# Kernel optimization log

Hardware: AMD Instinct MI355X
Metric: run time of the kernel (lower is better)

The kernel has to match this reference:

```python
import math
import jax, jax.numpy as jnp
from jax import lax

D_MODEL = 1024
BATCH = 32
SEQ = 256
DEPTH = 2
DEC_BATCH = 2
DEC_SEQ = 2048
PAST_LEN = 512

GRID_W = 64
N_AH_LAYERS = (DEPTH + 1) // 2
N_ML_LAYERS = DEPTH // 2
A_HEADS = 4
A_KV_HEADS = 2
A_GROUP = A_HEADS // A_KV_HEADS
A_HEAD_DIM = 128
A_Q = A_HEADS * A_HEAD_DIM
A_KV = A_KV_HEADS * A_HEAD_DIM
Q_BLOCK = 128
ROPE_THETA = 10000.0
HY_CH = D_MODEL // 2
HY_BANDS = 8
HY_EMB = 1 + 2 * HY_BANDS
HY_W = 64
HY_TARGET = 1e-2
HY_FAST_PCT = 0.3
HY_SLOW_PCT = 1.5
HY_MAX_DECAY = math.log(HY_TARGET) / HY_FAST_PCT
HY_MIN_DECAY = math.log(HY_TARGET) / HY_SLOW_PCT
AH_IN = A_Q + 2 * A_KV + 3 * HY_CH
AH_OUT = A_Q + HY_CH
ML_HEADS = 8
ML_HEAD_DIM = D_MODEL // ML_HEADS
ML_W = ML_HEADS * ML_HEAD_DIM
ML_IN = 4 * ML_W + 4 * ML_HEADS
ML_CHUNK = 64
D_FF = 2816
NORM_EPS = 1e-6
NEG_BIG = -1e30


def rms_norm(x, g):
    xf = x.astype(jnp.float32)
    y = xf * lax.rsqrt(jnp.mean(xf * xf, axis=-1, keepdims=True) + NORM_EPS)
    return (y * g.astype(jnp.float32)).astype(x.dtype)


def modulate(x, g, shift, scale):
    return rms_norm(x, g) * (1.0 + scale) + shift


def dwconv3(x, w, b):
    L = x.shape[1]
    xp = jnp.pad(x, ((0, 0), (1, 1), (0, 0)))
    return xp[:, :L] * w[0] + xp[:, 1:L + 1] * w[1] + xp[:, 2:] * w[2] + b


def axial_rope(L):
    rows = L // GRID_W
    row = jnp.repeat(jnp.arange(rows, dtype=jnp.float32), GRID_W)
    col = jnp.tile(jnp.arange(GRID_W, dtype=jnp.float32), rows)
    n_freq = A_HEAD_DIM // 4
    inv = ROPE_THETA ** (-jnp.arange(n_freq, dtype=jnp.float32) / n_freq)
    ang = jnp.concatenate([row[:, None] * inv, col[:, None] * inv], axis=-1)
    return jnp.cos(ang), jnp.sin(ang)


def apply_rope(x, cos, sin):
    half = x.shape[-1] // 2
    xf = x.astype(jnp.float32)
    x1, x2 = xf[..., :half], xf[..., half:]
    c, s = cos[None, :, None, :], sin[None, :, None, :]
    return jnp.concatenate([x1 * c - x2 * s, x1 * s + x2 * c], axis=-1).astype(x.dtype)


def block_attention(q, k, v):
    B, Lq = q.shape[0], q.shape[1]
    nb = Lq // Q_BLOCK
    qb = q.astype(jnp.float32).reshape(B, nb, Q_BLOCK, A_KV_HEADS, A_GROUP, A_HEAD_DIM)
    qb = jnp.moveaxis(qb, 1, 0)
    kf, vf = k.astype(jnp.float32), v.astype(jnp.float32)
    scale = A_HEAD_DIM ** -0.5

    def one_block(qi):
        s = jnp.einsum('bqkgd,bskd->bkgqs', qi, kf) * scale
        p = jax.nn.softmax(s, axis=-1)
        return jnp.einsum('bkgqs,bskd->bqkgd', p, vf)

    o = lax.map(one_block, qb)
    return jnp.moveaxis(o, 0, 1).reshape(B, Lq, A_Q).astype(q.dtype)


def hyena_filters(L, w1, b1, w2, b2, w3, b3, sin_freq):
    t = jnp.linspace(0.0, 1.0, L, dtype=jnp.float32)
    bands = jnp.arange(1, HY_BANDS + 1, dtype=jnp.float32)
    ang = 2.0 * jnp.pi * t[:, None] * bands
    z = jnp.concatenate([t[:, None], jnp.cos(ang), jnp.sin(ang)], axis=-1)
    h = jnp.sin(sin_freq[0] * (z @ w1 + b1))
    h = jnp.sin(sin_freq[1] * (h @ w2 + b2))
    filt = (h @ w3 + b3).astype(jnp.float32)
    deltas = jnp.abs(jnp.linspace(HY_MIN_DECAY, HY_MAX_DECAY, HY_CH, dtype=jnp.float32))
    window = jnp.exp(-t[:, None] * deltas)
    filt = filt.reshape(L, 2, HY_CH) * window[:, None, :]
    return filt[:, 0], filt[:, 1]


def long_conv(v, h):
    L = v.shape[1]
    n = 2 * L
    V = jnp.fft.rfft(v, n=n, axis=1)
    Hf = jnp.fft.rfft(h, n=n, axis=0)
    return jnp.fft.irfft(V * Hf[None], n=n, axis=1)[:, :L]


def hyena_mixer(u, conv_w, conv_b, w1, b1, w2, b2, w3, b3, sin_freq, skip):
    L = u.shape[1]
    uc = dwconv3(u, conv_w, conv_b)
    x0, x1, v = uc[..., :HY_CH], uc[..., HY_CH:2 * HY_CH], uc[..., 2 * HY_CH:]
    v = (v * x1).astype(jnp.float32)
    h_f, h_b = hyena_filters(L, w1, b1, w2, b2, w3, b3, sin_freq)
    y = long_conv(v, h_f) + jnp.flip(long_conv(jnp.flip(v, axis=1), h_b), axis=1) + skip * v
    return (y * x0).astype(u.dtype)


def attn_hyena_mixer(x, lat, w_in, w_out, q_norm, k_norm, hy):
    B, L, _ = x.shape
    proj = x @ w_in
    q = rms_norm(proj[..., :A_Q].reshape(B, L, A_HEADS, A_HEAD_DIM), q_norm)
    k = rms_norm(proj[..., A_Q:A_Q + A_KV].reshape(B, L, A_KV_HEADS, A_HEAD_DIM), k_norm)
    v = proj[..., A_Q + A_KV:A_Q + 2 * A_KV].reshape(B, L, A_KV_HEADS, A_HEAD_DIM)
    u = proj[..., A_Q + 2 * A_KV:]
    if lat is None:
        k_all, v_all = k, v
    else:
        (cos, sin), ctx_k, ctx_v = lat
        q = apply_rope(q, cos, sin)
        k_all = jnp.concatenate([apply_rope(k, cos, sin), ctx_k.astype(k.dtype)], axis=1)
        v_all = jnp.concatenate([v, ctx_v.astype(v.dtype)], axis=1)
    attn = block_attention(q, k_all, v_all)
    hyo = hyena_mixer(u, *hy)
    out = jnp.concatenate([attn, hyo], axis=-1) @ w_out
    return out, k, v


def mlstm_chunked(q, k, v, ig, fg, C0, n0, m0):
    B, H, L, dh = q.shape
    nc = L // ML_CHUNK

    def chunks(a):
        return jnp.moveaxis(a.reshape(B, H, nc, ML_CHUNK, *a.shape[3:]), 2, 0)

    lower = jnp.tril(jnp.ones((ML_CHUNK, ML_CHUNK), dtype=bool))

    def step(carry, inp):
        C, n, m = carry
        qc, kc, vc, ic, lfc = inp
        b = jnp.cumsum(lfc, axis=-1)
        dmat = jnp.where(lower, b[..., :, None] - b[..., None, :] + ic[..., None, :], NEG_BIG)
        inter = b + m[..., None]
        mt = jnp.maximum(inter, jnp.max(dmat, axis=-1))
        w_intra = jnp.exp(dmat - mt[..., None])
        w_inter = jnp.exp(inter - mt)
        s = jnp.einsum('bhtd,bhsd->bhts', qc, kc) * w_intra
        num = w_inter[..., None] * jnp.einsum('bhvk,bhtk->bhtv', C, qc) + jnp.einsum('bhts,bhsv->bhtv', s, vc)
        den = w_inter * jnp.einsum('bhk,bhtk->bht', n, qc) + jnp.sum(s, axis=-1)
        h = num / jnp.maximum(jnp.abs(den), jnp.exp(-mt))[..., None]
        m_new = mt[..., -1]
        w_state = jnp.exp(b[..., -1] + m - m_new)
        w_tok = jnp.exp(b[..., -1:] - b + ic - m_new[..., None])
        C_new = w_state[..., None, None] * C + jnp.einsum('bhs,bhsv,bhsk->bhvk', w_tok, vc, kc)
        n_new = w_state[..., None] * n + jnp.einsum('bhs,bhsk->bhk', w_tok, kc)
        return (C_new, n_new, m_new), h

    (C, n, m), h = lax.scan(step, (C0, n0, m0),
                            (chunks(q), chunks(k), chunks(v), chunks(ig), chunks(jax.nn.log_sigmoid(fg))))
    h = jnp.moveaxis(h, 0, 2).reshape(B, H, L, dh)
    return h, (C, n, m)


def mlstm_mixer(x, C0, n0, m0, w_in, b_gates, conv_w, conv_b, head_norm, w_out):
    B, L, _ = x.shape
    proj = x @ w_in
    qk = jax.nn.silu(dwconv3(proj[..., :2 * ML_W], conv_w, conv_b))
    v = proj[..., 2 * ML_W:3 * ML_W]
    o = proj[..., 3 * ML_W:4 * ML_W]
    gates = (proj[..., 4 * ML_W:] + b_gates).astype(jnp.float32)
    gates = gates.reshape(B, L, 4, ML_HEADS).transpose(2, 0, 3, 1)

    def heads(a):
        return a.reshape(B, L, ML_HEADS, ML_HEAD_DIM).transpose(0, 2, 1, 3).astype(jnp.float32)

    q = heads(qk[..., :ML_W])
    k = heads(qk[..., ML_W:]) * (ML_HEAD_DIM ** -0.5)
    vh = heads(v)
    C0, n0, m0 = C0.astype(jnp.float32), n0.astype(jnp.float32), m0.astype(jnp.float32)
    h_f, (Cf, nf, mf) = mlstm_chunked(q, k, vh, gates[0], gates[2], C0[:, 0], n0[:, 0], m0[:, 0])

    def rev(a):
        return jnp.flip(a, axis=2)

    h_b, (Cb, nb, mb) = mlstm_chunked(rev(q), rev(k), rev(vh), rev(gates[1]), rev(gates[3]),
                                      C0[:, 1], n0[:, 1], m0[:, 1])
    h = (h_f + rev(h_b)).transpose(0, 2, 1, 3)
    h = rms_norm(h, head_norm.reshape(ML_HEADS, ML_HEAD_DIM)).reshape(B, L, ML_W).astype(x.dtype)
    out = (h * jax.nn.sigmoid(o)) @ w_out
    state = (jnp.stack([Cf, Cb], axis=1), jnp.stack([nf, nb], axis=1), jnp.stack([mf, mb], axis=1))
    return out, state


def conv_ffn(x, w_up, conv_w, conv_b, w_down):
    h = dwconv3(x @ w_up, conv_w, conv_b)
    return (jax.nn.gelu(h[..., :D_FF], approximate=False) * h[..., D_FF:]) @ w_down


def setup_inputs(seed: int = 0) -> dict:
    key = jax.random.key(seed)
    keys = iter(jax.random.split(key, 64))

    def nrm(shape, scale):
        return scale * jax.random.normal(next(keys), shape, jnp.float32)

    def gain(shape):
        return 1.0 + nrm(shape, 0.05)

    LA, LM = N_AH_LAYERS, N_ML_LAYERS
    inp = {}
    inp['x_prompt'] = nrm((BATCH, SEQ, D_MODEL), 1.0)
    inp['x_sample'] = nrm((DEC_BATCH, DEC_SEQ, D_MODEL), 1.0)
    inp['cache_attn_k'] = nrm((DEC_BATCH, LA, PAST_LEN, A_KV_HEADS, A_HEAD_DIM), 1.0)
    inp['cache_attn_v'] = nrm((DEC_BATCH, LA, PAST_LEN, A_KV_HEADS, A_HEAD_DIM), 1.0)
    inp['state_mlstm_C'] = nrm((DEC_BATCH, LM, 2, ML_HEADS, ML_HEAD_DIM, ML_HEAD_DIM), 0.3)
    inp['state_mlstm_n'] = nrm((DEC_BATCH, LM, 2, ML_HEADS, ML_HEAD_DIM), 0.3)
    inp['state_mlstm_m'] = jax.random.uniform(next(keys), (DEC_BATCH, LM, 2, ML_HEADS), jnp.float32, 0.0, 3.0)
    inp['c'] = nrm((DEC_BATCH, D_MODEL), 1.0)
    inp['c_ctx'] = nrm((D_MODEL,), 1.0)
    inp['w_mod'] = nrm((DEPTH, D_MODEL, 6 * D_MODEL), 0.5 * D_MODEL ** -0.5)
    inp['b_mod'] = nrm((DEPTH, 6 * D_MODEL), 0.1)
    inp['norm_mix_pre'] = gain((DEPTH, D_MODEL))
    inp['norm_mix_post'] = gain((DEPTH, D_MODEL))
    inp['norm_ffn_pre'] = gain((DEPTH, D_MODEL))
    inp['norm_ffn_post'] = gain((DEPTH, D_MODEL))
# ... rest of the reference not shown
```

## Files before the change

### kernel.hip

```cpp
#include <hip/hip_runtime.h>
#include <hip/hip_cooperative_groups.h>
#include <cstdio>
#include <cstdint>
namespace cg = cooperative_groups;

typedef unsigned short bf16_t;
typedef short bf16x8 __attribute__((ext_vector_type(8)));
typedef short s16x4 __attribute__((ext_vector_type(4)));
typedef float f32x4 __attribute__((ext_vector_type(4)));
typedef float f32x8 __attribute__((ext_vector_type(8)));
typedef float f32x16 __attribute__((ext_vector_type(16)));
typedef unsigned u32x4 __attribute__((ext_vector_type(4)));
typedef unsigned u32x2 __attribute__((ext_vector_type(2)));

constexpr int T_TOK = 12288, TPR = 8192;
constexpr int LDS_BYTES = 131072;
constexpr int NPH = 21;

constexpr size_t OFF_WIN0 = 0, OFF_WOUT0 = 5242880, OFF_WUP0 = 7340032, OFF_WUP1 = 18874368, OFF_WDN0 = 30408704,
                 OFF_WDN1 = 36175872, OFF_WIN1 = 41943040, OFF_WOUT1 = 50855936, OFF_MOD = 52953088, OFF_P = 53100544,
                 OFF_G = 191512576, WS_END = 260718592;
constexpr size_t P_QA = 62914560, P_KA = 75497472, P_VA = 82313216, P_X0 = 89128960;
constexpr size_t P_GT = 100663296, P_A2 = 102236160;
constexpr size_t G_VV = 25165824, G_HB = 25165824;
constexpr size_t O_K = 12582912, O_V = 14680064, O_C = 16777216, O_N = 25165824, O_M = 25231360;

struct Params { const float* in[39]; float* out; char* ws; };

typedef __bf16 nbf16x2 __attribute__((ext_vector_type(2)));
typedef float nf32x2 __attribute__((ext_vector_type(2)));
__device__ __forceinline__ unsigned cvtpk(float lo, float hi) {
  nf32x2 v = {lo, hi};
  nbf16x2 b = __builtin_convertvector(v, nbf16x2);
  return __builtin_bit_cast(unsigned, b);
}
__device__ __forceinline__ bf16_t f2bf(float f) { return (bf16_t)(cvtpk(f, 0.f) & 0xffffu); }
__device__ __forceinline__ float bf2f(bf16_t h) { return __uint_as_float(((unsigned)h) << 16); }
__device__ __forceinline__ float bflo(unsigned w) { return __uint_as_float(w << 16); }
__device__ __forceinline__ float bfhi(unsigned w) { return __uint_as_float(w & 0xffff0000u); }
__device__ __forceinline__ float wave_sum(float v) {
#pragma unroll
  for (int o = 32; o > 0; o >>= 1) v += __shfl_xor(v, o);
  return v;
}
__device__ __forceinline__ int llane() { int l; asm volatile("v_mbcnt_lo_u32_b32 %0, -1, 0\n\tv_mbcnt_hi_u32_b32 %0, -1, %0" : "=v"(l)); return l; }
__device__ __forceinline__ int ltid(int wv) { return (wv << 6) | llane(); }
__device__ __forceinline__ int opq() { int z; asm volatile("s_mov_b32 %0, 0" : "=s"(z)); return z; }
__device__ __forceinline__ float silu_f(float x) { return x * __builtin_amdgcn_rcpf(1.f + __expf(-x)); }
__device__ __forceinline__ int crow(int r, int hi) { return (r & 3) + 8 * (r >> 2) + 4 * hi; }
__device__ __forceinline__ void unpack8(u32x4 w, float* f) {
  f[0] = bflo(w[0]); f[1] = bfhi(w[0]); f[2] = bflo(w[1]); f[3] = bfhi(w[1]);
  f[4] = bflo(w[2]); f[5] = bfhi(w[2]); f[6] = bflo(w[3]); f[7] = bfhi(w[3]);
}
__device__ __forceinline__ u32x4 pack8(const float* f) {
  u32x4 w = {cvtpk(f[0], f[1]), cvtpk(f[2], f[3]), cvtpk(f[4], f[5]), cvtpk(f[6], f[7])}; return w;
}

__device__ __forceinline__ void conv_w(const int wv, const float* __restrict__ W, bf16_t* __restrict__ Wt, int K, int N, int NP) {
  const int tidx = ltid(wv);
  extern __shared__ __attribute__((aligned(16))) char shm_raw[];
  float* tl = (float*)shm_raw;
  const int tid = tidx;
  const int ntn = NP / 64, ntiles = (K / 64) * ntn;
  for (int tile = blockIdx.x; tile < ntiles; tile += gridDim.x) {
    const int k0 = (tile / ntn) * 64, n0 = (tile % ntn) * 64;
    __syncthreads();
#pragma unroll
    for (int i = 0; i < 2; ++i) {
      int kr = (tid >> 4) + 32 * i, nc = (tid & 15) * 4;
      float4 v = make_float4(0.f, 0.f, 0.f, 0.f);
      if (n0 + nc < N) v = *(const float4*)(W + (long)(k0 + kr) * N + n0 + nc);
      float* d = tl + kr * 65 + nc; d[0] = v.x; d[1] = v.y; d[2] = v.z; d[3] = v.w;
    }
    __syncthreads();
    {
      int n = tid >> 3, kg = (tid & 7) * 8;
      u32x4 w;
      w[0] = cvtpk(tl[(kg + 0) * 65 + n], tl[(kg + 1) * 65 + n]);
      w[1] = cvtpk(tl[(kg + 2) * 65 + n], tl[(kg + 3) * 65 + n]);
      w[2] = cvtpk(tl[(kg + 4) * 65 + n], tl[(kg + 5) * 65 + n]);
      w[3] = cvtpk(tl[(kg + 6) * 65 + n], tl[(kg + 7) * 65 + n]);
      *(u32x4*)(Wt + (long)(n0 + n) * K + k0 + kg) = w;
    }
  }
  __syncthreads();
}

__device__ __forceinline__ void mod_phase(const int wv, const Params& p, const int zq, float* modv) {
  const int tidx = ltid(wv);
  extern __shared__ __attribute__((aligned(16))) char shm_raw[];
  float* red = (float*)shm_raw;
  const int tid = tidx;
  const float* cvec = p.in[zq + 7]; const float* cctx = p.in[zq + 8]; const float* bmod = p.in[zq + 10];
  for (int item = blockIdx.x; item < 192; item += gridDim.x) {
    const int l = item / 96, cb = (item % 96) * 64;
    const float* W = p.in[zq + 9] + (long)l * 1024 * 6144;
    const int cl = tid & 15, kg = tid >> 4;
    float a0[4] = {0, 0, 0, 0}, a1[4] = {0, 0, 0, 0}, a2[4] = {0, 0, 0, 0};
#pragma unroll 8
    for (int i = 0; i < 32; ++i) {
      int k = kg + 32 * i;
      float4 w = *(const float4*)(W + (long)k * 6144 + cb + cl * 4);
      float s0 = silu_f(cctx[k]), s1 = silu_f(cvec[k]), s2 = silu_f(cvec[1024 + k]);
      a0[0] += s0 * w.x; a0[1] += s0 * w.y; a0[2] += s0 * w.z; a0[3] += s0 * w.w;
      a1[0] += s1 * w.x; a1[1] += s1 * w.y; a1[2] += s1 * w.z; a1[3] += s1 * w.w;
      a2[0] += s2 * w.x; a2[1] += s2 * w.y; a2[2] += s2 * w.z; a2[3] += s2 * w.w;
    }
    __syncthreads();
#pragma unroll
    for (int j = 0; j < 4; ++j) {
      red[kg * 192 + 0 * 64 + cl * 4 + j] = a0[j];
      red[kg * 192 + 1 * 64 + cl * 4 + j] = a1[j];
      red[kg * 192 + 2 * 64 + cl * 4 + j] = a2[j];
    }
    __syncthreads();
    if (tid < 192) {
      float s = 0.f;
#pragma unroll 8
      for (int q = 0; q < 32; ++q) s += red[q * 192 + tid];
      int g = tid / 64, col = cb + (tid % 64);
      modv[(l * 3 + g) * 6144 + col] = s + bmod[l * 6144 + col];
    }
  }
  __syncthreads();
}

__device__ __forceinline__ void filt_phase(const int wv, const Params& p, const int zq, float* F256, float* F2048) {
  const int tidx = ltid(wv);
  extern __shared__ __attribute__((aligned(16))) char shm_raw[];
  float* z = (float*)shm_raw;
  float* h1 = z + 256;
  float* h2 = h1 + 512;
  const int tid = tidx;
  const float *w1 = p.in[zq + 25], *b1 = p.in[zq + 26], *w2 = p.in[zq + 27], *b2 = p.in[zq + 28], *w3 = p.in[zq + 29], *b3 = p.in[zq + 30], *sf = p.in[zq + 31], *skip = p.in[zq + 32];
  const float DMAX = -15.350567286626973f, DMIN = -3.0701134573253946f;
  for (int item = blockIdx.x; item < 288; item += gridDim.x) {
    const int L = item < 32 ? 256 : 2048; const int i0 = item < 32 ? item * 8 : (item - 32) * 8;
    float* F = item < 32 ? F256 : F2048;
    __syncthreads();
    if (tid < 136) {
      const int q = tid / 17, f = tid % 17;
      const float t = (float)(i0 + q) / (float)(L - 1);
      float v;
      if (f == 0) v = t;
      else if (f <= 8) v = cosf(6.283185307179586f * t * (float)f);
      else v = sinf(6.283185307179586f * t * (float)(f - 8));
      z[q * 32 + f] = v;
// ... 471 lines not shown
      if (ltid(wv) == 0) *sidx = (int)__hip_atomic_fetch_add(qctr, 1u, __ATOMIC_RELAXED, __HIP_MEMORY_SCOPE_AGENT);
      __syncthreads();
      const int it = __builtin_amdgcn_readfirstlane(*sidx);
      if (it >= 768) break;
      if (it < 256) {
        const int b = it / 128, cgp = (it / 16) % 8, tg = it % 16;
        { const long rb = 8192 + (long)b * 2048; hyena_item(F2048 + cgp * 64, VV + rb * 512 + cgp * 64, X0 + rb * 512 + cgp * 64, AO + rb * 1024 + 512 + cgp * 64, 2048, tg * 128 + wid * 16, (unsigned)lane); }
      } else {
        const int jj = it - 256; const int b = jj / 16, cgp = (jj / 2) % 8, tg = jj % 2;
        { const long rb = (long)b * 256; hyena_item(F256 + cgp * 64, VV + rb * 512 + cgp * 64, X0 + rb * 512 + cgp * 64, AO + rb * 1024 + 512 + cgp * 64, 256, tg * 128 + wid * 16, (unsigned)lane); }
      }
    }
  }
#endif
  __syncthreads();
}

__device__ __forceinline__ float erf_as(float x) {
  const float ax = fabsf(x);
  const float t = __builtin_amdgcn_rcpf(fmaf(0.3275911f, ax, 1.f));
  float p = fmaf(1.061405429f, t, -1.453152027f);
  p = fmaf(p, t, 1.421413741f); p = fmaf(p, t, -0.284496736f); p = fmaf(p, t, 0.254829592f);
  const float r = 1.f - p * t * __expf(-ax * ax);
  return copysignf(r, x);
}
__device__ __forceinline__ float gelu_f(float x) { return 0.5f * x * (1.f + erf_as(x * 0.70710678118654752f)); }
__device__ __forceinline__ void ffn_act_phase(const int wv, const bf16_t* __restrict__ P, const float* __restrict__ cw, const float* __restrict__ cb, bf16_t* __restrict__ G) {
  const int tidx = ltid(wv);
  const int tid = tidx;
  if (tid >= 352) return;
  const int c8 = tid * 8;
  float w1[3][8], w2[3][8], b1[8], b2[8];
#pragma unroll
  for (int e = 0; e < 8; ++e) {
#pragma unroll
    for (int k = 0; k < 3; ++k) { w1[k][e] = cw[k * 5632 + c8 + e]; w2[k][e] = cw[k * 5632 + 2816 + c8 + e]; }
    b1[e] = cb[c8 + e]; b2[e] = cb[2816 + c8 + e];
  }
  for (int item = blockIdx.x; item < T_TOK / 16; item += gridDim.x) {
    const int r0 = item * 16;
    const int L = r0 < TPR ? 256 : 2048;
    const int tl0 = r0 < TPR ? r0 % 256 : (r0 - TPR) % 2048;
    float am[8], a0[8], ap[8], gm[8], g0[8], gp[8];
    const u32x4 z4 = {0u, 0u, 0u, 0u};
    {
      const bf16_t* b = P + (long)r0 * 5632 + c8;
      u32x4 x = (tl0 > 0) ? *(const u32x4*)(b - 5632) : z4; unpack8(x, am);
      x = (tl0 > 0) ? *(const u32x4*)(b - 5632 + 2816) : z4; unpack8(x, gm);
      x = *(const u32x4*)(b); unpack8(x, a0);
      x = *(const u32x4*)(b + 2816); unpack8(x, g0);
    }
    for (int r = 0; r < 16; ++r) {
      const bf16_t* b = P + (long)(r0 + r) * 5632 + c8;
      const bool vn = (tl0 + r) < L - 1;
      u32x4 x = vn ? *(const u32x4*)(b + 5632) : z4; unpack8(x, ap);
      x = vn ? *(const u32x4*)(b + 5632 + 2816) : z4; unpack8(x, gp);
      float o[8];
#pragma unroll
      for (int e = 0; e < 8; ++e) {
        float h1 = w1[0][e] * am[e] + w1[1][e] * a0[e] + w1[2][e] * ap[e] + b1[e];
        float h2 = w2[0][e] * gm[e] + w2[1][e] * g0[e] + w2[2][e] * gp[e] + b2[e];
        o[e] = gelu_f(h1) * h2;
        am[e] = a0[e]; a0[e] = ap[e]; gm[e] = g0[e]; g0[e] = gp[e];
      }
      *(u32x4*)(G + (long)(r0 + r) * 2816 + c8) = pack8(o);
    }
  }
}

template <int K>
__device__ __forceinline__ f32x16 mma_nt(const bf16_t* A, int lda, const bf16_t* B, int ldb, f32x16 acc, int r32, int hi) {
  bf16x8 a[K / 16], b[K / 16];
#pragma unroll
  for (int k0 = 0; k0 < K / 16; ++k0) {
    a[k0] = *reinterpret_cast<const bf16x8*>(A + r32 * lda + k0 * 16 + 8 * hi);
    b[k0] = *reinterpret_cast<const bf16x8*>(B + r32 * ldb + k0 * 16 + 8 * hi);
  }
#pragma unroll
  for (int k0 = 0; k0 < K / 16; ++k0) acc = __builtin_amdgcn_mfma_f32_32x32x16_bf16(a[k0], b[k0], acc, 0, 0, 0);
  return acc;
}

__device__ __forceinline__ void mlstm_phase(const int wv, const Params& p, const int zq, const bf16_t* __restrict__ P1, const float* __restrict__ GT,
                                            bf16_t* __restrict__ HF, bf16_t* __restrict__ HB) {
  const int tidx = ltid(wv);
  extern __shared__ __attribute__((aligned(16))) char shm_raw[];
  bf16_t* Qs = (bf16_t*)shm_raw;
  bf16_t* Ks = Qs + 64 * 136;
  bf16_t* KwT = Ks + 64 * 136;
  bf16_t* VsT = KwT + 128 * 72;
  bf16_t* Wb = VsT + 128 * 72;
  bf16_t* Cb = Wb + 64 * 72;
  float* gbuf = (float*)(Cb + 128 * 136);
  float* sclv = gbuf + 400; float* wintv = sclv + 64; float* nvec = wintv + 64;
  float* cwl = nvec + 128;
  const int tid = tidx, wid = wv, lane = tid & 63, r32 = lane & 31, hi = lane >> 5;
  const float* cw = p.in[zq + 35]; const float* cbias = p.in[zq + 36]; const float* bg = p.in[zq + 34];
  for (int u = blockIdx.x; u < 544; u += gridDim.x) {
    int seq, h, dir;
    if (u < 32) { seq = 32 + u / 16; h = (u / 2) % 8; dir = u % 2; } else { int j = u - 32; seq = j / 16; h = (j / 2) % 8; dir = j % 2; }
    const int L = seq < 32 ? 256 : 2048;
    const long rowbase = seq < 32 ? (long)seq * 256 : 8192 + (long)(seq - 32) * 2048;
    __syncthreads();
    f32x16 cacc[2]; float m = 0.f;
    const int vb2 = wid >> 1;
    if (seq >= 32) {
      const int b = seq - 32;
      const float* Cin = p.in[zq + 4] + (long)((b * 2 + dir) * 8 + h) * 16384;
#pragma unroll
      for (int i = 0; i < 2; ++i) { const int kb = (wid & 1) * 2 + i;
#pragma unroll
        for (int r = 0; r < 16; ++r) cacc[i][r] = Cin[(vb2 * 32 + crow(r, hi)) * 128 + kb * 32 + r32]; }
      if (tid < 128) nvec[tid] = p.in[zq + 5][((b * 2 + dir) * 8 + h) * 128 + tid];
      m = p.in[zq + 6][(b * 2 + dir) * 8 + h];
    } else {
#pragma unroll
      for (int i = 0; i < 2; ++i)
#pragma unroll
        for (int r = 0; r < 16; ++r) cacc[i][r] = 0.f;
      if (tid < 128) nvec[tid] = 0.f;
    }
#pragma unroll
    for (int i = 0; i < 2; ++i) { const int kb = (wid & 1) * 2 + i;
#pragma unroll
      for (int r = 0; r < 16; ++r) Cb[(vb2 * 32 + crow(r, hi)) * 136 + kb * 32 + r32] = f2bf(cacc[i][r]); }
    if (tid < 256) {
      const int col = (tid < 128) ? (h * 128 + tid) : (1024 + h * 128 + (tid - 128));
      cwl[tid] = cw[col]; cwl[256 + tid] = cw[2048 + col]; cwl[512 + tid] = cw[4096 + col]; cwl[768 + tid] = cbias[col];
    }
    const float bgi = bg[dir * 8 + h], bgf = bg[16 + dir * 8 + h];
    __syncthreads();
    const int nch = L / 64;
    u32x4 rq[2][3], rk[2][3], rv[2]; float g_i = 0.f, g_f = 0.f;
#define ML_LOADRAW(chn) do { \
      const int tcr_ = (chn) * 64 + lane; const int posr_ = dir ? (L - 1 - tcr_) : tcr_; \
      const bf16_t* rp_ = P1 + (rowbase + posr_) * 4096 + h * 128 + wv * 16; \
      const bool hm_ = posr_ > 0, hp_ = posr_ < L - 1; const u32x4 z4_ = {0u, 0u, 0u, 0u}; \
      _Pragma("unroll") for (int hf = 0; hf < 2; ++hf) { \
        rq[hf][0] = hm_ ? *(const u32x4*)(rp_ - 4096 + hf * 8) : z4_; rq[hf][1] = *(const u32x4*)(rp_ + hf * 8); \
        rq[hf][2] = hp_ ? *(const u32x4*)(rp_ + 4096 + hf * 8) : z4_; \
        rk[hf][0] = hm_ ? *(const u32x4*)(rp_ - 4096 + 1024 + hf * 8) : z4_; rk[hf][1] = *(const u32x4*)(rp_ + 1024 + hf * 8); \
        rk[hf][2] = hp_ ? *(const u32x4*)(rp_ + 4096 + 1024 + hf * 8) : z4_; \
        rv[hf] = *(const u32x4*)(rp_ + 2048 + hf * 8); } \
      if (wid == 7) { const float* gr_ = GT + (rowbase + posr_) * 32; g_i = gr_[dir * 8 + h]; g_f = gr_[16 + dir * 8 + h]; } \
    } while (0)
#define ML_GATES(setp, mval) do { float* av_ = gbuf + (setp) * 200; float* Mv_ = av_ + 64; float* bv_ = Mv_ + 64; float* scal_ = bv_ + 64; \
      const float ic_ = g_i + bgi; const float fp_ = g_f + bgf; \
      const float lf_ = fminf(fp_, 0.f) - __logf(1.f + __expf(-fabsf(fp_))); \
      float bc_ = lf_; \
      _Pragma("unroll") for (int off = 1; off < 64; off <<= 1) { float t_ = __shfl_up(bc_, off); if (lane >= off) bc_ += t_; } \
      const float a_ = ic_ - bc_; float pm_ = a_; \
      _Pragma("unroll") for (int off = 1; off < 64; off <<= 1) { float t_ = __shfl_up(pm_, off); if (lane >= off) pm_ = fmaxf(pm_, t_); } \
      const float M_ = fmaxf((mval), pm_); \
      av_[lane] = a_; Mv_[lane] = M_; bv_[lane] = bc_; if (lane == 63) { scal_[0] = M_; scal_[1] = bc_; } } while (0)
    ML_LOADRAW(0);
    if (wid == 7) ML_GATES(0, m);
    for (int ch = 0; ch < nch; ++ch) {
      float* av = gbuf + (ch & 1) * 200; float* Mv = av + 64; float* bv = Mv + 64; float* scal = bv + 64;
      float kf[16];
      {
        const int r = lane, c16 = wv * 16;
#pragma unroll
        for (int hf = 0; hf < 2; ++hf) {
          float um[8], u0[8], up[8], qf[8];
          { unpack8(rq[hf][0], um); unpack8(rq[hf][1], u0); unpack8(rq[hf][2], up);
#pragma unroll
            for (int e = 0; e < 8; ++e) { const int c = c16 + hf * 8 + e;
              qf[e] = silu_f(cwl[c] * um[e] + cwl[256 + c] * u0[e] + cwl[512 + c] * up[e] + cwl[768 + c]); }
            *(u32x4*)(Qs + r * 136 + c16 + hf * 8) = pack8(qf); }
          { unpack8(rk[hf][0], um); unpack8(rk[hf][1], u0); unpack8(rk[hf][2], up);
#pragma unroll
            for (int e = 0; e < 8; ++e) { const int c = 128 + c16 + hf * 8 + e;
              qf[e] = 0.088388347648318440f * silu_f(cwl[c] * um[e] + cwl[256 + c] * u0[e] + cwl[512 + c] * up[e] + cwl[768 + c]);
              kf[hf * 8 + e] = qf[e]; }
            *(u32x4*)(Ks + r * 136 + c16 + hf * 8) = pack8(qf); }
          { const u32x4 wv4 = rv[hf];
            bf16_t* vd = VsT + (c16 + hf * 8) * 72 + r;
            vd[0 * 72] = (bf16_t)(wv4[0] & 0xffff); vd[1 * 72] = (bf16_t)(wv4[0] >> 16);
            vd[2 * 72] = (bf16_t)(wv4[1] & 0xffff); vd[3 * 72] = (bf16_t)(wv4[1] >> 16);
            vd[4 * 72] = (bf16_t)(wv4[2] & 0xffff); vd[5 * 72] = (bf16_t)(wv4[2] >> 16);
            vd[6 * 72] = (bf16_t)(wv4[3] & 0xffff); vd[7 * 72] = (bf16_t)(wv4[3] >> 16); }
        }
      }
      if (ch + 1 < nch) ML_LOADRAW(ch + 1);
      __syncthreads();
      const float M63 = scal[0], b63 = scal[1];
      const float m_new = b63 + M63;
      const float w_state = __expf(m - M63);
      {
        const float wt = __expf(av[lane] - M63);
        bf16_t* kd = KwT + (wv * 16) * 72 + lane;
#pragma unroll
        for (int e = 0; e < 16; ++e) kd[e * 72] = f2bf(kf[e] * wt);
      }
      __syncthreads();
      if (wid == 7 && ch + 1 < nch) ML_GATES((ch + 1) & 1, m_new);
      const int tb = wid & 1, vb = wid >> 1;
      if (wid < 4) {
        const int sb = wid >> 1;
        f32x16 s = {};
        if (sb <= tb) { s = mma_nt<64>(Qs + tb * 32 * 136, 136, Ks + sb * 32 * 136, 136, s, r32, hi); s = mma_nt<64>(Qs + tb * 32 * 136 + 64, 136, Ks + sb * 32 * 136 + 64, 136, s, r32, hi); }
        const int sc = sb * 32 + r32; const float as = av[sc];
#pragma unroll
        for (int r = 0; r < 16; ++r) {
          const int t = tb * 32 + crow(r, hi);
          float w = (sc <= t) ? s[r] * __expf(as - Mv[t]) : 0.f;
          Wb[t * 72 + sc] = f2bf(w);
        }
      }
      f32x16 inter = {};
      inter = mma_nt<64>(Qs + tb * 32 * 136, 136, Cb + vb * 32 * 136, 136, inter, r32, hi); inter = mma_nt<64>(Qs + tb * 32 * 136 + 64, 136, Cb + vb * 32 * 136 + 64, 136, inter, r32, hi);
      __syncthreads();
      {
        const int t = tid >> 3, part = tid & 7;
        float wsum[8]; unpack8(*(const u32x4*)(Wb + t * 72 + part * 8), wsum);
        float dw = 0.f;
#pragma unroll
        for (int e = 0; e < 8; ++e) dw += wsum[e];
        float q0[8], q1[8]; unpack8(*(const u32x4*)(Qs + t * 136 + part * 16), q0); unpack8(*(const u32x4*)(Qs + t * 136 + part * 16 + 8), q1);
        float dq = 0.f;
#pragma unroll
        for (int e = 0; e < 8; ++e) dq += q0[e] * nvec[part * 16 + e] + q1[e] * nvec[part * 16 + 8 + e];
        dw += __shfl_xor(dw, 1); dw += __shfl_xor(dw, 2); dw += __shfl_xor(dw, 4);
        dq += __shfl_xor(dq, 1); dq += __shfl_xor(dq, 2); dq += __shfl_xor(dq, 4);
        if (part == 0) {
          const float Mt = Mv[t];
          const float wint = __expf(m - Mt);
          const float den = wint * dq + dw;
          const float mt = bv[t] + Mt;
          sclv[t] = 1.f / fmaxf(fabsf(den), __expf(-mt));
          wintv[t] = wint;
        }
      }
      __syncthreads();
      {
        f32x16 num;
#pragma unroll
        for (int r = 0; r < 16; ++r) num[r] = inter[r] * wintv[tb * 32 + crow(r, hi)];
        num = mma_nt<64>(Wb + tb * 32 * 72, 72, VsT + vb * 32 * 72, 72, num, r32, hi);
        bf16_t* Hout = dir ? HB : HF;
#pragma unroll
        for (int r = 0; r < 16; ++r) {
          const int t = tb * 32 + crow(r, hi);
          const int tc = ch * 64 + t; const int pos = dir ? (L - 1 - tc) : tc;
          Hout[(rowbase + pos) * 1024 + h * 128 + vb * 32 + r32] = f2bf(num[r] * sclv[t]);
        }
      }
#pragma unroll
      for (int i = 0; i < 2; ++i) {
        const int kb = (wid & 1) * 2 + i;
#pragma unroll
        for (int r = 0; r < 16; ++r) cacc[i][r] *= w_state;
        cacc[i] = mma_nt<64>(VsT + vb2 * 32 * 72, 72, KwT + kb * 32 * 72, 72, cacc[i], r32, hi);
#pragma unroll
        for (int r = 0; r < 16; ++r) Cb[(vb2 * 32 + crow(r, hi)) * 136 + kb * 32 + r32] = f2bf(cacc[i][r]);
      }
      if (tid < 128) {
        float s = 0.f;
#pragma unroll
        for (int q = 0; q < 8; ++q) { float f[8]; unpack8(*(const u32x4*)(KwT + tid * 72 + q * 8), f);
#pragma unroll
          for (int e = 0; e < 8; ++e) s += f[e]; }
        nvec[tid] = w_state * nvec[tid] + s;
      }
      m = m_new;
      __syncthreads();
    }
    if (seq < 32) {
      float* Co = p.out + O_C + (long)((seq * 2 + dir) * 8 + h) * 16384;
#pragma unroll
      for (int i = 0; i < 2; ++i) { const int kb = (wid & 1) * 2 + i;
#pragma unroll
        for (int r = 0; r < 16; ++r) Co[(vb2 * 32 + crow(r, hi)) * 128 + kb * 32 + r32] = cacc[i][r]; }
      if (tid < 128) p.out[O_N + ((seq * 2 + dir) * 8 + h) * 128 + tid] = nvec[tid];
      if (tid == 0) p.out[O_M + (seq * 2 + dir) * 8 + h] = m;
    }
  }
  __syncthreads();
}

#undef ML_LOADRAW
#undef ML_GATES
__device__ __forceinline__ void mlstm_post(const int wv, const Params& p, const int zq, const bf16_t* __restrict__ HF, const bf16_t* __restrict__ HB,
                                           const bf16_t* __restrict__ P1, bf16_t* __restrict__ A) {
  const int tidx = ltid(wv);
  const int wid = wv, lane = tidx & 63;
  const float* hn = p.in[zq + 37];
  for (int row = blockIdx.x * 8 + wid; row < T_TOK; row += gridDim.x * 8) {
    float hv[16], t0[8], t1[8];
    unpack8(*(const u32x4*)(HF + (long)row * 1024 + lane * 16), hv); unpack8(*(const u32x4*)(HF + (long)row * 1024 + lane * 16 + 8), hv + 8);
    unpack8(*(const u32x4*)(HB + (long)row * 1024 + lane * 16), t0); unpack8(*(const u32x4*)(HB + (long)row * 1024 + lane * 16 + 8), t1);
    float ss = 0.f;
#pragma unroll
    for (int e = 0; e < 8; ++e) { hv[e] += t0[e]; hv[8 + e] += t1[e]; }
#pragma unroll
    for (int e = 0; e < 16; ++e) ss += hv[e] * hv[e];
    ss += __shfl_xor(ss, 1); ss += __shfl_xor(ss, 2); ss += __shfl_xor(ss, 4);
    const float rs = rsqrtf(ss * (1.f / 128.f) + 1e-6f);
    float ov[16];
    unpack8(*(const u32x4*)(P1 + (long)row * 4096 + 3072 + lane * 16), ov); unpack8(*(const u32x4*)(P1 + (long)row * 4096 + 3072 + lane * 16 + 8), ov + 8);
    float y[16];
#pragma unroll
    for (int e = 0; e < 16; ++e) y[e] = hv[e] * rs * hn[lane * 16 + e] * (1.f / (1.f + __expf(-ov[e])));
    *(u32x4*)(A + (long)row * 1024 + lane * 16) = pack8(y);
    *(u32x4*)(A + (long)row * 1024 + lane * 16 + 8) = pack8(y + 8);
  }
}

__device__ __forceinline__ void gsync(const int wv, unsigned* bar, const unsigned k) {
  const int tidx = ltid(wv);
  asm volatile("s_waitcnt vmcnt(0)" ::: "memory");
  __syncthreads();
  if (tidx == 0) {
    __builtin_amdgcn_fence(__ATOMIC_RELEASE, "agent");
    asm volatile("s_waitcnt vmcnt(0)" ::: "memory");
    const unsigned g = blockIdx.x & 7u;
    const unsigned ng = (gridDim.x + 7u - g) >> 3;
    const unsigned ngroups = gridDim.x < 8u ? gridDim.x : 8u;
    const unsigned old = __hip_atomic_fetch_add(bar + g * 32, 1u, __ATOMIC_RELAXED, __HIP_MEMORY_SCOPE_AGENT);
    if (old + 1u == k * ng) {
      const unsigned o2 = __hip_atomic_fetch_add(bar + 256, 1u, __ATOMIC_RELAXED, __HIP_MEMORY_SCOPE_AGENT);
      if (o2 + 1u == k * ngroups) {
#pragma unroll
        for (int q = 0; q < 8; ++q) __hip_atomic_store(bar + 512 + q * 32, k, __ATOMIC_RELAXED, __HIP_MEMORY_SCOPE_AGENT);
      }
    }
    while (__hip_atomic_load(bar + 512 + g * 32, __ATOMIC_RELAXED, __HIP_MEMORY_SCOPE_AGENT) < k) __builtin_amdgcn_s_sleep(4);
    __builtin_amdgcn_fence(__ATOMIC_ACQUIRE, "agent");
    asm volatile("s_waitcnt vmcnt(0)" ::: "memory");
  }
  __syncthreads();
}

__global__ void __launch_bounds__(512) mega(Params p, int ph_lo, int ph_hi) {
  const int wv = __builtin_amdgcn_readfirstlane(threadIdx.x >> 6);
  if (ph_hi < 0) { cg::this_grid().sync(); }
  unsigned* bar = (unsigned*)(p.ws + WS_END);
  char* ws = p.ws;
  bf16_t* Wt_in0 = (bf16_t*)(ws + OFF_WIN0); bf16_t* Wt_out0 = (bf16_t*)(ws + OFF_WOUT0);
  bf16_t* Wt_up0 = (bf16_t*)(ws + OFF_WUP0); bf16_t* Wt_up1 = (bf16_t*)(ws + OFF_WUP1);
  bf16_t* Wt_dn0 = (bf16_t*)(ws + OFF_WDN0); bf16_t* Wt_dn1 = (bf16_t*)(ws + OFF_WDN1);
  bf16_t* Wt_in1 = (bf16_t*)(ws + OFF_WIN1); bf16_t* Wt_out1 = (bf16_t*)(ws + OFF_WOUT1);
  float* modv = (float*)(ws + OFF_MOD);
  char* Pr = ws + OFF_P; char* Gr = ws + OFF_G;
  bf16_t* Pb = (bf16_t*)Pr; bf16_t* R = (bf16_t*)Pr;
  bf16_t* QA = (bf16_t*)(Pr + P_QA); bf16_t* KA = (bf16_t*)(Pr + P_KA); bf16_t* VA = (bf16_t*)(Pr + P_VA); bf16_t* X0 = (bf16_t*)(Pr + P_X0);
  float* GT = (float*)(Pr + P_GT); bf16_t* A2 = (bf16_t*)(Pr + P_A2);
  bf16_t* A = (bf16_t*)Gr; bf16_t* Gb = (bf16_t*)Gr; float* VV = (float*)(Gr + G_VV);
  bf16_t* HF = (bf16_t*)Gr; bf16_t* HB = (bf16_t*)(Gr + G_HB);
  float* X = p.out;
  float* F256 = p.out + O_C + 512; float* F2048 = p.out + O_C + 512 * 512 + 512;
  const float* mod0 = modv; const float* mod1 = modv + 3 * 6144;
  unsigned bk = 0;
#define PH(i, ...) if (ph_lo <= (i) && (i) < ph_hi) { const int zq = opq(); __VA_ARGS__; if ((i) + 1 < ph_hi) gsync(wv, bar, ++bk); }
  PH(0, {
    conv_w(wv, p.in[zq + 19], Wt_in0, 1024, 2560, 2560);
    conv_w(wv, p.in[zq + 20], Wt_out0, 1024, 1024, 1024);
    conv_w(wv, p.in[zq + 15], Wt_up0, 1024, 5632, 5632);
    conv_w(wv, p.in[zq + 15] + (long)1024 * 5632, Wt_up1, 1024, 5632, 5632);
    conv_w(wv, p.in[zq + 18], Wt_dn0, 2816, 1024, 1024);
    conv_w(wv, p.in[zq + 18] + (long)2816 * 1024, Wt_dn1, 2816, 1024, 1024);
    conv_w(wv, p.in[zq + 33], Wt_in1, 1024, 4128, 4352);
    conv_w(wv, p.in[zq + 38], Wt_out1, 1024, 1024, 1024);
    mod_phase(wv, p, zq, modv);
    filt_phase(wv, p, zq, F256, F2048);
  })
  PH(1, (row_phase<true, false, true>(wv, p, zq, nullptr, nullptr, mod0, 0, nullptr, p.in[zq + 11], mod0, 0, A)))
  PH(2, (gemm_phase<0, 2560>(wv, A, Wt_in0, 2560, 1024, Pb, nullptr)))
  PH(3, post_inproj0(wv, p, zq, Pb, QA, KA, VA, VV, X0))
  PH(4, mix0_phase(wv, p, zq, QA, KA, VA, VV, X0, F256, F2048, A))
  PH(5, (gemm_phase<0, 1024>(wv, A, Wt_out0, 1024, 1024, R, nullptr)))
  PH(6, (row_phase<true, true, true>(wv, p, zq, R, p.in[zq + 12], mod0, 2, X, p.in[zq + 13], mod0, 3, A)))
  PH(7, (gemm_phase<0, 5632>(wv, A, Wt_up0, 5632, 1024, Pb, nullptr)))
  PH(8, ffn_act_phase(wv, Pb, p.in[zq + 16], p.in[zq + 17], Gb))
  PH(9, (gemm_phase<0, 1024>(wv, Gb, Wt_dn0, 1024, 2816, R, nullptr)))
  PH(10, (row_phase<false, true, true>(wv, p, zq, R, p.in[zq + 14], mod0, 5, X, p.in[zq + 11] + 1024, mod1, 0, A)))
  PH(11, (gemm_phase<2, 4096>(wv, A, Wt_in1, 4352, 1024, Pb, GT)))
  PH(13, mlstm_phase(wv, p, zq, Pb, GT, HF, HB))
  PH(14, mlstm_post(wv, p, zq, HF, HB, Pb, A2))
  PH(15, (gemm_phase<0, 1024>(wv, A2, Wt_out1, 1024, 1024, R, nullptr)))
  PH(16, (row_phase<false, true, true>(wv, p, zq, R, p.in[zq + 12] + 1024, mod1, 2, X, p.in[zq + 13] + 1024, mod1, 3, A)))
  PH(17, (gemm_phase<0, 5632>(wv, A, Wt_up1, 5632, 1024, Pb, nullptr)))
  PH(18, ffn_act_phase(wv, Pb, p.in[zq + 16] + 3 * 5632, p.in[zq + 17] + 5632, Gb))
  PH(19, (gemm_phase<0, 1024>(wv, Gb, Wt_dn1, 1024, 2816, R, nullptr)))
  PH(20, (row_phase<false, true, false>(wv, p, zq, R, p.in[zq + 14] + 1024, mod1, 5, X, nullptr, mod1, 0, nullptr)))
#undef PH
}

extern "C" void kernel_launch(void* const* d_in, const int* in_sizes, int n_in, void* d_out, int out_size, void* d_ws, size_t ws_size,
                              hipStream_t stream) {
  static int grid_blocks = 0;
  if (!grid_blocks) {
    if (ws_size < WS_END + 4096) fprintf(stderr, "kernel_launch: workspace too small: %zu < %zu\n", ws_size, (size_t)WS_END);
    hipFuncSetAttribute((const void*)mega, hipFuncAttributeMaxDynamicSharedMemorySize, LDS_BYTES);
    int dev = 0, cus = 0, per = 0;
    hipGetDevice(&dev);
    hipDeviceGetAttribute(&cus, hipDeviceAttributeMultiprocessorCount, dev);
    hipOccupancyMaxActiveBlocksPerMultiprocessor(&per, mega, 512, LDS_BYTES);
    if (per < 1) { fprintf(stderr, "kernel_launch: occupancy query returned %d\n", per); per = 1; }
    grid_blocks = cus;
  }
  Params p{};
  for (int i = 0; i < 39; ++i) p.in[i] = (const float*)d_in[i];
  p.out = (float*)d_out; p.ws = (char*)d_ws;
  int lo = 0, hi = NPH;
  (void)hipMemsetAsync((char*)d_ws + WS_END, 0, 4096, stream);
  void* args[] = {&p, &lo, &hi};
  hipError_t e = hipLaunchCooperativeKernel((void*)mega, dim3(grid_blocks), dim3(512), args, LDS_BYTES, stream);
  if (e != hipSuccess) fprintf(stderr, "cooperative launch failed: %s (grid %d)\n", hipGetErrorString(e), grid_blocks);
}
```

Baseline: 1.831 ms.

## Parallelise long-sequence mLSTM over chunks with a cross-chunk state scan

Splits each long latent mLSTM sequence into 32 independent chunk items. A first pass computes per-chunk local state deltas and gate maxima. A separate scan phase then combines the chunk states in order, and a second pass recomputes the outputs from each chunk's prefix state. This removes the long serial 32-chunk critical path that a few blocks used to run alone. The layer-1 weight conversions move into the first mLSTM pass to fill idle blocks. The cost is extra grid barriers, a redundant recompute of the K/V chunk work, and bf16 rounding of intermediate chunk states.

```diff
diff --git a/kernel.hip b/kernel.hip
--- a/kernel.hip
+++ b/kernel.hip
@@ -15,7 +15,7 @@
 
 constexpr int T_TOK = 12288, TPR = 8192;
 constexpr int LDS_BYTES = 131072;
-constexpr int NPH = 21;
+constexpr int NPH = 40;
 
 constexpr size_t OFF_WIN0 = 0, OFF_WOUT0 = 5242880, OFF_WUP0 = 7340032, OFF_WUP1 = 18874368, OFF_WDN0 = 30408704,
                  OFF_WDN1 = 36175872, OFF_WIN1 = 41943040, OFF_WOUT1 = 50855936, OFF_MOD = 52953088, OFF_P = 53100544,
@@ -56,13 +56,14 @@
   u32x4 w = {cvtpk(f[0], f[1]), cvtpk(f[2], f[3]), cvtpk(f[4], f[5]), cvtpk(f[6], f[7])}; return w;
 }
 
-__device__ __forceinline__ void conv_w(const int wv, const float* __restrict__ W, bf16_t* __restrict__ Wt, int K, int N, int NP) {
+__device__ __forceinline__ void conv_w(const int wv, const float* __restrict__ W, bf16_t* __restrict__ Wt, int K, int N, int NP, int b0 = 0) {
   const int tidx = ltid(wv);
   extern __shared__ __attribute__((aligned(16))) char shm_raw[];
   float* tl = (float*)shm_raw;
   const int tid = tidx;
   const int ntn = NP / 64, ntiles = (K / 64) * ntn;
-  for (int tile = blockIdx.x; tile < ntiles; tile += gridDim.x) {
+  if ((int)blockIdx.x < b0) return;
+  for (int tile = (int)blockIdx.x - b0; tile < ntiles; tile += (int)gridDim.x - b0) {
     const int k0 = (tile / ntn) * 64, n0 = (tile % ntn) * 64;
     __syncthreads();
 #pragma unroll
@@ -700,7 +701,8 @@
 }
 
 __device__ __forceinline__ void mlstm_phase(const int wv, const Params& p, const int zq, const bf16_t* __restrict__ P1, const float* __restrict__ GT,
-                                            bf16_t* __restrict__ HF, bf16_t* __restrict__ HB) {
+                                            bf16_t* __restrict__ HF, bf16_t* __restrict__ HB,
+                                            bf16_t* DC, float* DN, float* SC, const int pass) {
   const int tidx = ltid(wv);
   extern __shared__ __attribute__((aligned(16))) char shm_raw[];
   bf16_t* Qs = (bf16_t*)shm_raw;
@@ -714,41 +716,41 @@
   float* cwl = nvec + 128;
   const int tid = tidx, wid = wv, lane = tid & 63, r32 = lane & 31, hi = lane >> 5;
   const float* cw = p.in[zq + 35]; const float* cbias = p.in[zq + 36]; const float* bg = p.in[zq + 34];
-  for (int u = blockIdx.x; u < 544; u += gridDim.x) {
-    int seq, h, dir;
-    if (u < 32) { seq = 32 + u / 16; h = (u / 2) % 8; dir = u % 2; } else { int j = u - 32; seq = j / 16; h = (j / 2) % 8; dir = j % 2; }
+  const int nitems = pass == 0 ? 1536 : 1024;
+  for (int it = blockIdx.x; it < nitems; it += gridDim.x) {
+    int mode, seq, h, dir, c0, c1, su = 0;
+    if (pass == 0 && it < 512) { mode = 0; seq = it / 16; h = (it / 2) % 8; dir = it % 2; c0 = 0; c1 = 4; }
+    else { su = pass == 0 ? it - 512 : it; const int sidx = su >> 5; mode = pass == 0 ? 1 : 2;
+           seq = 32 + sidx / 16; h = (sidx / 2) % 8; dir = sidx % 2; c0 = su & 31; c1 = c0 + 1; }
+    const bool do_out = mode != 1;
     const int L = seq < 32 ? 256 : 2048;
     const long rowbase = seq < 32 ? (long)seq * 256 : 8192 + (long)(seq - 32) * 2048;
     __syncthreads();
-    f32x16 cacc[2]; float m = 0.f;
+    f32x16 cacc[2]; float m = (mode == 1) ? -1e30f : 0.f;
     const int vb2 = wid >> 1;
-    if (seq >= 32) {
-      const int b = seq - 32;
-      const float* Cin = p.in[zq + 4] + (long)((b * 2 + dir) * 8 + h) * 16384;
+#pragma unroll
+    for (int i = 0; i < 2; ++i)
+#pragma unroll
+      for (int r = 0; r < 16; ++r) cacc[i][r] = 0.f;
+    if (mode == 2) {
+#pragma unroll
+      for (int i = 0; i < 4; ++i) { const int id = tid + 512 * i, row = id >> 4, ck = id & 15;
+        *(u32x4*)(Cb + row * 136 + ck * 8) = *(const u32x4*)(DC + (long)su * 16384 + row * 128 + ck * 8); }
+      if (tid < 128) nvec[tid] = DN[su * 128 + tid];
+      m = SC[su * 4 + 2];
+    } else {
 #pragma unroll
       for (int i = 0; i < 2; ++i) { const int kb = (wid & 1) * 2 + i;
 #pragma unroll
-        for (int r = 0; r < 16; ++r) cacc[i][r] = Cin[(vb2 * 32 + crow(r, hi)) * 128 + kb * 32 + r32]; }
-      if (tid < 128) nvec[tid] = p.in[zq + 5][((b * 2 + dir) * 8 + h) * 128 + tid];
-      m = p.in[zq + 6][(b * 2 + dir) * 8 + h];
-    } else {
-#pragma unroll
-      for (int i = 0; i < 2; ++i)
-#pragma unroll
-        for (int r = 0; r < 16; ++r) cacc[i][r] = 0.f;
+        for (int r = 0; r < 16; ++r) Cb[(vb2 * 32 + crow(r, hi)) * 136 + kb * 32 + r32] = 0; }
       if (tid < 128) nvec[tid] = 0.f;
     }
-#pragma unroll
-    for (int i = 0; i < 2; ++i) { const int kb = (wid & 1) * 2 + i;
-#pragma unroll
-      for (int r = 0; r < 16; ++r) Cb[(vb2 * 32 + crow(r, hi)) * 136 + kb * 32 + r32] = f2bf(cacc[i][r]); }
     if (tid < 256) {
       const int col = (tid < 128) ? (h * 128 + tid) : (1024 + h * 128 + (tid - 128));
       cwl[tid] = cw[col]; cwl[256 + tid] = cw[2048 + col]; cwl[512 + tid] = cw[4096 + col]; cwl[768 + tid] = cbias[col];
     }
     const float bgi = bg[dir * 8 + h], bgf = bg[16 + dir * 8 + h];
     __syncthreads();
-    const int nch = L / 64;
     u32x4 rq[2][3], rk[2][3], rv[2]; float g_i = 0.f, g_f = 0.f;
 #define ML_LOADRAW(chn) do { \
       const int tcr_ = (chn) * 64 + lane; const int posr_ = dir ? (L - 1 - tcr_) : tcr_; \
@@ -771,9 +773,10 @@
       _Pragma("unroll") for (int off = 1; off < 64; off <<= 1) { float t_ = __shfl_up(pm_, off); if (lane >= off) pm_ = fmaxf(pm_, t_); } \
       const float M_ = fmaxf((mval), pm_); \
       av_[lane] = a_; Mv_[lane] = M_; bv_[lane] = bc_; if (lane == 63) { scal_[0] = M_; scal_[1] = bc_; } } while (0)
-    ML_LOADRAW(0);
-    if (wid == 7) ML_GATES(0, m);
-    for (int ch = 0; ch < nch; ++ch) {
+    float sv_M = 0.f, sv_b = 0.f;
+    ML_LOADRAW(c0);
+    if (wid == 7) ML_GATES(c0 & 1, m);
+    for (int ch = c0; ch < c1; ++ch) {
       float* av = gbuf + (ch & 1) * 200; float* Mv = av + 64; float* bv = Mv + 64; float* scal = bv + 64;
       float kf[16];
       {
@@ -781,7 +784,7 @@
 #pragma unroll
         for (int hf = 0; hf < 2; ++hf) {
           float um[8], u0[8], up[8], qf[8];
-          { unpack8(rq[hf][0], um); unpack8(rq[hf][1], u0); unpack8(rq[hf][2], up);
+          if (do_out) { unpack8(rq[hf][0], um); unpack8(rq[hf][1], u0); unpack8(rq[hf][2], up);
 #pragma unroll
             for (int e = 0; e < 8; ++e) { const int c = c16 + hf * 8 + e;
               qf[e] = silu_f(cwl[c] * um[e] + cwl[256 + c] * u0[e] + cwl[512 + c] * up[e] + cwl[768 + c]); }
@@ -800,9 +803,10 @@
             vd[6 * 72] = (bf16_t)(wv4[3] & 0xffff); vd[7 * 72] = (bf16_t)(wv4[3] >> 16); }
         }
       }
-      if (ch + 1 < nch) ML_LOADRAW(ch + 1);
+      if (ch + 1 < c1) ML_LOADRAW(ch + 1);
       __syncthreads();
       const float M63 = scal[0], b63 = scal[1];
+      sv_M = M63; sv_b = b63;
       const float m_new = b63 + M63;
       const float w_state = __expf(m - M63);
       {
@@ -812,9 +816,9 @@
         for (int e = 0; e < 16; ++e) kd[e * 72] = f2bf(kf[e] * wt);
       }
       __syncthreads();
-      if (wid == 7 && ch + 1 < nch) ML_GATES((ch + 1) & 1, m_new);
+      if (wid == 7 && ch + 1 < c1) ML_GATES((ch + 1) & 1, m_new);
       const int tb = wid & 1, vb = wid >> 1;
-      if (wid < 4) {
+      if (do_out && wid < 4) {
         const int sb = wid >> 1;
         f32x16 s = {};
         if (sb <= tb) { s = mma_nt<64>(Qs + tb * 32 * 136, 136, Ks + sb * 32 * 136, 136, s, r32, hi); s = mma_nt<64>(Qs + tb * 32 * 136 + 64, 136, Ks + sb * 32 * 136 + 64, 136, s, r32, hi); }
@@ -827,9 +831,9 @@
         }
       }
       f32x16 inter = {};
-      inter = mma_nt<64>(Qs + tb * 32 * 136, 136, Cb + vb * 32 * 136, 136, inter, r32, hi); inter = mma_nt<64>(Qs + tb * 32 * 136 + 64, 136, Cb + vb * 32 * 136 + 64, 136, inter, r32, hi);
+      if (do_out) inter = mma_nt<64>(Qs + tb * 32 * 136, 136, Cb + vb * 32 * 136, 136, inter, r32, hi); if (do_out) inter = mma_nt<64>(Qs + tb * 32 * 136 + 64, 136, Cb + vb * 32 * 136 + 64, 136, inter, r32, hi);
       __syncthreads();
-      {
+      if (do_out) {
         const int t = tid >> 3, part = tid & 7;
         float wsum[8]; unpack8(*(const u32x4*)(Wb + t * 72 + part * 8), wsum);
         float dw = 0.f;
@@ -851,7 +855,7 @@
         }
       }
       __syncthreads();
-      {
+      if (do_out) {
         f32x16 num;
 #pragma unroll
         for (int r = 0; r < 16; ++r) num[r] = inter[r] * wintv[tb * 32 + crow(r, hi)];
@@ -884,7 +888,7 @@
       m = m_new;
       __syncthreads();
     }
-    if (seq < 32) {
+    if (mode == 0) {
       float* Co = p.out + O_C + (long)((seq * 2 + dir) * 8 + h) * 16384;
 #pragma unroll
       for (int i = 0; i < 2; ++i) { const int kb = (wid & 1) * 2 + i;
@@ -892,9 +896,56 @@
         for (int r = 0; r < 16; ++r) Co[(vb2 * 32 + crow(r, hi)) * 128 + kb * 32 + r32] = cacc[i][r]; }
       if (tid < 128) p.out[O_N + ((seq * 2 + dir) * 8 + h) * 128 + tid] = nvec[tid];
       if (tid == 0) p.out[O_M + (seq * 2 + dir) * 8 + h] = m;
+    } else if (mode == 1) {
+#pragma unroll
+      for (int i = 0; i < 4; ++i) { const int id = tid + 512 * i, row = id >> 4, ck = id & 15;
+        *(u32x4*)(DC + (long)su * 16384 + row * 128 + ck * 8) = *(const u32x4*)(Cb + row * 136 + ck * 8); }
+      if (tid < 128) DN[su * 128 + tid] = nvec[tid];
+      if (tid == 0) { SC[su * 4] = sv_M; SC[su * 4 + 1] = sv_b; }
     }
   }
   __syncthreads();
+}
+
+__device__ __forceinline__ void mlstm_scan(const int wv, const Params& p, const int zq, bf16_t* DC, float* DN, float* SC) {
+  const int tidx = ltid(wv);
+  for (int g = blockIdx.x * 512 + tidx; g < 32 * 4096; g += gridDim.x * 512) {
+    const int sidx = g >> 12, e4 = (g & 4095) * 4;
+    const int b = sidx >> 4, h = (sidx >> 1) & 7, dir = sidx & 1;
+    const float4 c0 = *(const float4*)(p.in[zq + 4] + (long)((b * 2 + dir) * 8 + h) * 16384 + e4);
+    float C0 = c0.x, C1 = c0.y, C2 = c0.z, C3 = c0.w;
+    float m = p.in[zq + 6][(b * 2 + dir) * 8 + h];
+#pragma unroll 4
+    for (int c = 0; c < 32; ++c) {
+      const int u = sidx * 32 + c;
+      const float amax = SC[u * 4], b63 = SC[u * 4 + 1];
+      const float Mc = fmaxf(m, amax);
+      const float ws = __expf(m - Mc), wd = __expf(amax - Mc);
+      u32x2* dp = (u32x2*)(DC + (long)u * 16384 + e4);
+      const u32x2 d = *dp;
+      u32x2 o = {cvtpk(C0, C1), cvtpk(C2, C3)};
+      *dp = o;
+      C0 = ws * C0 + wd * bflo(d[0]); C1 = ws * C1 + wd * bfhi(d[0]); C2 = ws * C2 + wd * bflo(d[1]); C3 = ws * C3 + wd * bfhi(d[1]);
+      m = b63 + Mc;
+    }
+  }
+  for (int g = blockIdx.x * 512 + tidx; g < 32 * 128; g += gridDim.x * 512) {
+    const int sidx = g >> 7, k = g & 127;
+    const int b = sidx >> 4, h = (sidx >> 1) & 7, dir = sidx & 1;
+    float n = p.in[zq + 5][((b * 2 + dir) * 8 + h) * 128 + k];
+    float m = p.in[zq + 6][(b * 2 + dir) * 8 + h];
+    for (int c = 0; c < 32; ++c) {
+      const int u = sidx * 32 + c;
+      const float amax = SC[u * 4], b63 = SC[u * 4 + 1];
+      const float Mc = fmaxf(m, amax);
+      const float ws = __expf(m - Mc), wd = __expf(amax - Mc);
+      const float dn = DN[u * 128 + k];
+      DN[u * 128 + k] = n;
+      if (k == 0) SC[u * 4 + 2] = m;
+      n = ws * n + wd * dn;
+      m = b63 + Mc;
+    }
+  }
 }
 
 #undef ML_LOADRAW
@@ -966,6 +1017,7 @@
   float* GT = (float*)(Pr + P_GT); bf16_t* A2 = (bf16_t*)(Pr + P_A2);
   bf16_t* A = (bf16_t*)Gr; bf16_t* Gb = (bf16_t*)Gr; float* VV = (float*)(Gr + G_VV);
   bf16_t* HF = (bf16_t*)Gr; bf16_t* HB = (bf16_t*)(Gr + G_HB);
+  bf16_t* DCb = (bf16_t*)(Pr + P_A2); float* DNb = (float*)(Gr + 50331648); float* SCb = DNb + 1024 * 128;
   float* X = p.out;
   float* F256 = p.out + O_C + 512; float* F2048 = p.out + O_C + 512 * 512 + 512;
   const float* mod0 = modv; const float* mod1 = modv + 3 * 6144;
@@ -975,11 +1027,8 @@
     conv_w(wv, p.in[zq + 19], Wt_in0, 1024, 2560, 2560);
     conv_w(wv, p.in[zq + 20], Wt_out0, 1024, 1024, 1024);
     conv_w(wv, p.in[zq + 15], Wt_up0, 1024, 5632, 5632);
-    conv_w(wv, p.in[zq + 15] + (long)1024 * 5632, Wt_up1, 1024, 5632, 5632);
     conv_w(wv, p.in[zq + 18], Wt_dn0, 2816, 1024, 1024);
-    conv_w(wv, p.in[zq + 18] + (long)2816 * 1024, Wt_dn1, 2816, 1024, 1024);
     conv_w(wv, p.in[zq + 33], Wt_in1, 1024, 4128, 4352);
-    conv_w(wv, p.in[zq + 38], Wt_out1, 1024, 1024, 1024);
     mod_phase(wv, p, zq, modv);
     filt_phase(wv, p, zq, F256, F2048);
   })
@@ -994,14 +1043,21 @@
   PH(9, (gemm_phase<0, 1024>(wv, Gb, Wt_dn0, 1024, 2816, R, nullptr)))
   PH(10, (row_phase<false, true, true>(wv, p, zq, R, p.in[zq + 14], mod0, 5, X, p.in[zq + 11] + 1024, mod1, 0, A)))
   PH(11, (gemm_phase<2, 4096>(wv, A, Wt_in1, 4352, 1024, Pb, GT)))
-  PH(13, mlstm_phase(wv, p, zq, Pb, GT, HF, HB))
+  PH(12, {
+    mlstm_phase(wv, p, zq, Pb, GT, HF, HB, DCb, DNb, SCb, 0);
+    conv_w(wv, p.in[zq + 15] + (long)1024 * 5632, Wt_up1, 1024, 5632, 5632);
+    conv_w(wv, p.in[zq + 18] + (long)2816 * 1024, Wt_dn1, 2816, 1024, 1024);
+    conv_w(wv, p.in[zq + 38], Wt_out1, 1024, 1024, 1024);
+  })
+  PH(13, mlstm_scan(wv, p, zq, DCb, DNb, SCb))
+  PH(21, mlstm_phase(wv, p, zq, Pb, GT, HF, HB, DCb, DNb, SCb, 1))
   PH(14, mlstm_post(wv, p, zq, HF, HB, Pb, A2))
   PH(15, (gemm_phase<0, 1024>(wv, A2, Wt_out1, 1024, 1024, R, nullptr)))
   PH(16, (row_phase<false, true, true>(wv, p, zq, R, p.in[zq + 12] + 1024, mod1, 2, X, p.in[zq + 13] + 1024, mod1, 3, A)))
   PH(17, (gemm_phase<0, 5632>(wv, A, Wt_up1, 5632, 1024, Pb, nullptr)))
   PH(18, ffn_act_phase(wv, Pb, p.in[zq + 16] + 3 * 5632, p.in[zq + 17] + 5632, Gb))
   PH(19, (gemm_phase<0, 1024>(wv, Gb, Wt_dn1, 1024, 2816, R, nullptr)))
-  PH(20, (row_phase<false, true, false>(wv, p, zq, R, p.in[zq + 14] + 1024, mod1, 5, X, nullptr, mod1, 0, nullptr)))
+  PH(39, (row_phase<false, true, false>(wv, p, zq, R, p.in[zq + 14] + 1024, mod1, 5, X, nullptr, mod1, 0, nullptr)))
 #undef PH
 }
 
```

Measured after the change: 1.678 ms. -8.4%, faster.
